# Performance work log

Hardware: AMD Instinct MI355X
Metric: run time of the kernel (lower is better)

Reference implementation:

```python
"""Hybrid decoder layer (Hymba-style parallel head groups).

One trunk layer:
  h  = RMSNorm(x)
  z  = h @ W_in  (one combined projection; columns split between the two mixers)
  A  = causal sliding-window GQA (window 128) with ALiBi bias and per-head sinks
  R  = RWKV-7 time mixing (token-shift lerp, data-dependent decay, generalised delta-rule state)
  x  = x + concat([A, R]) @ W_out
  x  = x + relu(RMSNorm(x) @ W_up)^2 @ W_down
Then a final RMSNorm.

Inputs: x (BATCH, SEQ, D_MODEL) float32 plus per-layer parameters stacked on a leading DEPTH axis.
Output: (BATCH, SEQ, D_MODEL).
"""
import jax, jax.numpy as jnp
from jax import lax

D_MODEL = 1024
BATCH = 16
SEQ = 4096
DEPTH = 1

HEAD_DIM = 64
N_ATTN_HEADS = 8
N_KV_HEADS = 2
GQA_GROUP = N_ATTN_HEADS // N_KV_HEADS
ATTN_WIDTH = N_ATTN_HEADS * HEAD_DIM
KV_WIDTH = N_KV_HEADS * HEAD_DIM
N_RWKV_HEADS = 8
RWKV_WIDTH = N_RWKV_HEADS * HEAD_DIM
MIX_WIDTH = ATTN_WIDTH + RWKV_WIDTH
WINDOW = 128
BLOCK = 128
DECAY_LORA = 64
ICLR_LORA = 64
GATE_LORA = 128
RWKV_SHIFT_WIDTH = 3 * RWKV_WIDTH + DECAY_LORA + ICLR_LORA + GATE_LORA
IN_WIDTH = ATTN_WIDTH + 2 * KV_WIDTH + RWKV_SHIFT_WIDTH
D_FF = 4 * D_MODEL
RMS_EPS = 1e-6
GN_EPS = 64e-5
L2_EPS = 1e-12
NEG_INF = -1e30


def rms_norm(x, g):
    xf = x.astype(jnp.float32)
    y = xf * lax.rsqrt(jnp.mean(xf * xf, axis=-1, keepdims=True) + RMS_EPS)
    return (y * g.astype(jnp.float32)).astype(x.dtype)


def alibi_slopes():
    h = jnp.arange(1, N_ATTN_HEADS + 1, dtype=jnp.float32)
    return jnp.exp2(-8.0 * h / N_ATTN_HEADS)


def sliding_window_attention(q, k, v, sinks):
    B, T = q.shape[0], q.shape[1]
    nb = T // BLOCK
    qb = q.reshape(B, nb, BLOCK, N_KV_HEADS, GQA_GROUP, HEAD_DIM)

    def band(t):
        tp = jnp.pad(t, ((0, 0), (BLOCK, 0), (0, 0), (0, 0)))
        tp = tp.reshape(B, nb + 1, BLOCK, N_KV_HEADS, HEAD_DIM)
        return jnp.concatenate([tp[:, :-1], tp[:, 1:]], axis=2)

    kb, vb = band(k), band(v)
    s = jnp.einsum('bnqkgd,bnskd->bnkgqs', qb, kb).astype(jnp.float32) * (HEAD_DIM ** -0.5)
    qi = jnp.arange(BLOCK)[:, None]
    kj = jnp.arange(2 * BLOCK)[None, :]
    dist = qi - kj + BLOCK
    bias = -alibi_slopes().reshape(N_KV_HEADS, GQA_GROUP, 1, 1) * dist.astype(jnp.float32)
    key_pos = jnp.arange(nb)[:, None] * BLOCK + jnp.arange(2 * BLOCK)[None, :] - BLOCK
    valid = ((dist >= 0) & (dist < WINDOW))[None] & (key_pos >= 0)[:, None, :]
    s = jnp.where(valid[None, :, None, None], s + bias, NEG_INF)
    sink = sinks.astype(jnp.float32).reshape(1, 1, N_KV_HEADS, GQA_GROUP, 1, 1)
    m = jnp.maximum(jnp.max(s, axis=-1, keepdims=True), sink)
    e = jnp.exp(s - m)
    p = e / (jnp.sum(e, axis=-1, keepdims=True) + jnp.exp(sink - m))
    o = jnp.einsum('bnkgqs,bnskd->bnqkgd', p.astype(vb.dtype), vb)
    return o.reshape(B, T, ATTN_WIDTH)


def rwkv7_recurrence(r, w, k, v, a, b):
    B, _, H, N = r.shape

    def step(S, inp):
        rt, wt, kt, vt, at, bt = inp
        sa = jnp.einsum('bhij,bhj->bhi', S, at)
        S = S * wt[:, :, None, :] + sa[..., None] * bt[:, :, None, :] + vt[..., None] * kt[:, :, None, :]
        return S, jnp.einsum('bhij,bhj->bhi', S, rt)

    xs = tuple(jnp.moveaxis(t, 1, 0) for t in (r, w, k, v, a, b))
    S0 = jnp.zeros((B, H, N, N), jnp.float32)
    _, y = lax.scan(step, S0, xs)
    return jnp.moveaxis(y, 0, 1)


def rwkv7_time_mix(xr, xk, xv, xw, xa, xg, w0, w2, a0, a2, g2, k_k, k_a, r_k, ln_w, ln_b):
    out_dtype = xr.dtype
    f = lambda t: t.astype(jnp.float32)
    xr, xk, xv, xw, xa, xg = f(xr), f(xk), f(xv), f(xw), f(xa), f(xg)
    B, T, _ = xr.shape
    heads = lambda t: t.reshape(B, T, N_RWKV_HEADS, HEAD_DIM)
    w_log = -jax.nn.softplus(-(f(w0) + jnp.tanh(xw) @ f(w2))) - 0.5
    decay = jnp.exp(-jnp.exp(w_log))
    a = jax.nn.sigmoid(f(a0) + xa @ f(a2))
    g = jax.nn.sigmoid(xg) @ f(g2)
    kk = heads(xk * f(k_k))
    kk = kk / jnp.maximum(jnp.sqrt(jnp.sum(kk * kk, axis=-1, keepdims=True)), L2_EPS)
    k = xk * (1.0 + (a - 1.0) * f(k_a))
    r_h, k_h, v_h, a_h = heads(xr), heads(k), heads(xv), heads(a)
    y = rwkv7_recurrence(r_h, heads(decay), k_h, v_h, -kk, kk * a_h)
    mu = jnp.mean(y, axis=-1, keepdims=True)
    var = jnp.mean(jnp.square(y - mu), axis=-1, keepdims=True)
    y = ((y - mu) * lax.rsqrt(var + GN_EPS)).reshape(B, T, RWKV_WIDTH) * f(ln_w) + f(ln_b)
    bonus = jnp.sum(r_h * k_h * f(r_k).reshape(N_RWKV_HEADS, HEAD_DIM), axis=-1, keepdims=True) * v_h
    y = (y + bonus.reshape(B, T, RWKV_WIDTH)) * g
    return y.astype(out_dtype)


def setup_inputs(seed: int = 0) -> dict:
    key = jax.random.key(seed)
    ks = jax.random.split(key, 20)
    f32 = jnp.float32
    L = DEPTH

    def nrm(k, shape, scale):
        return jax.random.normal(k, shape, f32) * scale

    return {
        'x': nrm(ks[0], (BATCH, SEQ, D_MODEL), 1.0),
        'attn_norm_g': 1.0 + nrm(ks[1], (L, D_MODEL), 0.02),
        'w_in': nrm(ks[2], (L, D_MODEL, IN_WIDTH), D_MODEL ** -0.5),
        'attn_sinks': nrm(ks[3], (L, N_ATTN_HEADS), 1.0),
        'rwkv_mu': jax.random.uniform(ks[4], (L, RWKV_SHIFT_WIDTH), f32),
        'w0': jax.random.uniform(ks[5], (L, RWKV_WIDTH), f32, -4.0, 0.0),
        'w2': nrm(ks[6], (L, DECAY_LORA, RWKV_WIDTH), 0.5 * DECAY_LORA ** -0.5),
        'a0': nrm(ks[7], (L, RWKV_WIDTH), 0.1),
        'a2': nrm(ks[8], (L, ICLR_LORA, RWKV_WIDTH), ICLR_LORA ** -0.5),
        'g2': nrm(ks[9], (L, GATE_LORA, RWKV_WIDTH), GATE_LORA ** -0.5),
        'k_k': 0.85 + nrm(ks[10], (L, RWKV_WIDTH), 0.02),
        'k_a': 1.0 + nrm(ks[11], (L, RWKV_WIDTH), 0.02),
        'r_k': nrm(ks[12], (L, RWKV_WIDTH), 0.1),
        'ln_x_w': 1.0 + nrm(ks[13], (L, RWKV_WIDTH), 0.02),
        'ln_x_b': nrm(ks[14], (L, RWKV_WIDTH), 0.02),
        'w_out': nrm(ks[15], (L, MIX_WIDTH, D_MODEL), MIX_WIDTH ** -0.5),
        'mlp_norm_g': 1.0 + nrm(ks[16], (L, D_MODEL), 0.02),
        'w_up': nrm(ks[17], (L, D_MODEL, D_FF), D_MODEL ** -0.5),
        'w_down': nrm(ks[18], (L, D_FF, D_MODEL), D_FF ** -0.5),
        'final_norm_g': 1.0 + nrm(ks[19], (D_MODEL,), 0.02),
    }


def reference(x, attn_norm_g, w_in, attn_sinks, rwkv_mu, w0, w2, a0, a2, g2, k_k, k_a, r_k,
              ln_x_w, ln_x_b, w_out, mlp_norm_g, w_up, w_down, final_norm_g):
    B, T, _ = x.shape
    c1 = ATTN_WIDTH
    c2 = c1 + KV_WIDTH
    c3 = c2 + KV_WIDTH
    r1 = RWKV_WIDTH
    r2 = 2 * RWKV_WIDTH
    r3 = 3 * RWKV_WIDTH
    r4 = r3 + DECAY_LORA
    r5 = r4 + ICLR_LORA
    for l in range(DEPTH):
        h = rms_norm(x, attn_norm_g[l])
        z = h @ w_in[l]
        q = z[..., :c1].reshape(B, T, N_ATTN_HEADS, HEAD_DIM)
        ka = z[..., c1:c2].reshape(B, T, N_KV_HEADS, HEAD_DIM)
        va = z[..., c2:c3].reshape(B, T, N_KV_HEADS, HEAD_DIM)
        attn_out = sliding_window_attention(q, ka, va, attn_sinks[l])
        zr = z[..., c3:]
        zr_prev = jnp.pad(zr, ((0, 0), (1, 0), (0, 0)))[:, :-1]
        zs = zr + (zr_prev - zr) * rwkv_mu[l]
        rwkv_out = rwkv7_time_mix(zs[..., :r1], zs[..., r1:r2], zs[..., r2:r3],
                                  zs[..., r3:r4], zs[..., r4:r5], zs[..., r5:],
                                  w0[l], w2[l], a0[l], a2[l], g2[l], k_k[l], k_a[l], r_k[l],
                                  ln_x_w[l], ln_x_b[l])
        x = x + jnp.concatenate([attn_out, rwkv_out], axis=-1) @ w_out[l]
        h = rms_norm(x, mlp_norm_g[l])
        x = x + jnp.square(jax.nn.relu(h @ w_up[l])) @ w_down[l]
    return rms_norm(x, final_norm_g)
```

## Files before the change

kernel.hip:

```cpp
#include <hip/hip_runtime.h>
#include <hip/hip_cooperative_groups.h>
#include <cstdio>
#include <cstdint>
namespace cg = cooperative_groups;
namespace pg8 {
#define PG8_LAS __attribute__((address_space(3)))
typedef unsigned short bf16_t;
typedef short bf16x8 __attribute__((ext_vector_type(8)));
typedef float f32x4 __attribute__((ext_vector_type(4)));
typedef unsigned u32x4 __attribute__((ext_vector_type(4)));
constexpr int BM = 256, BK = 64, HALF = 128, HTB = HALF * BK * 2  , STAGE_BYTES = 8 * HTB, NXCD = 8, WGM = 8;

__host__ __device__ __forceinline__ int lds_byte(int r, int c) { const int st = (r >> 4) * 2 + (c >> 5), rr = r & 15, cc = c & 31, ob = rr * 64 + cc * 2; return st * 1024 + (ob ^ (((ob >> 9) & 1) << 5)); }
__host__ __device__ __forceinline__ void stage_rc(int b, int& R, int& C) { const int st = b / 1024, sb = b % 1024, swz = sb ^ (((sb >> 9) & 1) << 5); R = (st >> 1) * 16 + swz / 64; C = (st & 1) * 32 + (swz % 64) / 2; }
__host__ __device__ __forceinline__ int perm32(int rho) { const int n = rho >> 4, i = rho & 15; return 8 * (i >> 2) + 4 * n + (i & 3); }

struct Unit { int pm, pn; };
struct Gemm { const bf16_t* A; const bf16_t* Bt; int M, N, K; };

struct StaticOrder {
    int nM, nN, nwg, G, c;
    __host__ __device__ void init(int M, int N, int G_, int c_) { nM = M / BM; nN = N / BM; nwg = nM * nN; G = G_; c = c_; }
    __host__ __device__ bool next(int i, Unit& u) const {
        const long L = (long)i * G + c; if (L >= nwg) return false;
        int wgid = (int)L; { const int q = nwg / NXCD, r = nwg % NXCD, xcd = wgid % NXCD, off = wgid / NXCD; wgid = (xcd < r ? xcd * (q + 1) : r * (q + 1) + (xcd - r) * q) + off; }
        const int nig = WGM * nN, gid = wgid / nig, fm = gid * WGM, gsz = (nM - fm) < WGM ? (nM - fm) : WGM;
        u.pm = fm + ((wgid % nig) % gsz); u.pn = (wgid % nig) / gsz; return true;
    }
    __device__ __forceinline__ void a_ready(const Unit&) const {}
    __device__ __forceinline__ void done(const Unit&) const {}
};

__device__ __forceinline__ unsigned cvt_pk_bf16(float lo, float hi) { unsigned r; asm volatile("v_cvt_pk_bf16_f32 %0, %1, %2" : "=v"(r) : "v"(lo), "v"(hi)); return r; }
template <int ACT  > struct EpiBf16 {
    static constexpr bool PERM = true, AFTER_DRAIN = false; static_assert(ACT == 0 || ACT == 2, "EpiBf16: ACT is 0 (none) or 2 (relu squared)");
    bf16_t* O; int ldc; const float* bias; int split_cols; size_t split_stride; float scale0;
    __device__ __forceinline__ void operator()(const f32x4 (&acc)[2][2][4][2], const Unit& u, int wr, int wc, int fr, int fq) const {
        const int row0 = u.pm * BM + wr * 64 + fr; int colt = u.pn * BM; bf16_t* base = O;
        float sc = 1.f; if (split_cols) { const int t = colt / split_cols; base += (size_t)t * split_stride; colt -= t * split_cols; if (t == 0) sc = scale0; }
        const int col0 = colt + wc * 32 + 8 * fq, bcol0 = u.pn * BM + wc * 32 + 8 * fq;
        f32x4 bv[2][2];
#pragma unroll
        for (int bj = 0; bj < 2; ++bj)
#pragma unroll
            for (int n = 0; n < 2; ++n) bv[bj][n] = bias ? *(const f32x4*)(bias + bcol0 + bj * HALF + 4 * n) : (f32x4){0.f, 0.f, 0.f, 0.f};
#pragma unroll
        for (int ai = 0; ai < 2; ++ai)
#pragma unroll
            for (int m = 0; m < 4; ++m) { bf16_t* rowp = base + (size_t)(row0 + ai * HALF + m * 16) * ldc + col0;
#pragma unroll
                for (int bj = 0; bj < 2; ++bj) { f32x4 v0 = acc[ai][bj][m][0] + bv[bj][0], v1 = acc[ai][bj][m][1] + bv[bj][1];
                    if (ACT == 2) { v0 = __builtin_elementwise_max(v0, (f32x4){0.f, 0.f, 0.f, 0.f}); v1 = __builtin_elementwise_max(v1, (f32x4){0.f, 0.f, 0.f, 0.f}); v0 = v0 * v0; v1 = v1 * v1; }
                    v0 = v0 * sc; v1 = v1 * sc; u32x4 w; w.x = cvt_pk_bf16(v0[0], v0[1]); w.y = cvt_pk_bf16(v0[2], v0[3]); w.z = cvt_pk_bf16(v1[0], v1[1]); w.w = cvt_pk_bf16(v1[2], v1[3]);
                    *(u32x4*)(rowp + bj * HALF) = w; } }
    }
};
struct EpiResF32 {
    static constexpr bool PERM = false, AFTER_DRAIN = false;
    const float* base; float* out; int ldc;
    __device__ __forceinline__ void operator()(const f32x4 (&acc)[2][2][4][2], const Unit& u, int wr, int wc, int fr, int fq) const {
        const int col0 = u.pn * BM + wc * 32 + 4 * fq;
#pragma unroll
        for (int ai = 0; ai < 2; ++ai)
#pragma unroll
            for (int m = 0; m < 4; ++m) { const int r = ai * HALF + wr * 64 + m * 16 + fr; const size_t off = (size_t)(u.pm * BM + r) * ldc + col0;
#pragma unroll
                for (int bj = 0; bj < 2; ++bj)
#pragma unroll
                    for (int n = 0; n < 2; ++n) { const f32x4 bs = *(const f32x4*)(base + off + bj * HALF + n * 16); const f32x4 o = bs + acc[ai][bj][m][n]; *(f32x4*)(out + off + bj * HALF + n * 16) = o; }
                if (m & 1) asm volatile("" ::: "memory"); }
    }
};
struct PanelOrder {
    int pm, nN;
    __device__ __forceinline__ bool next(int i, Unit& u) const { if (i >= nN) return false; u.pm = pm; u.pn = i; return true; }
    __device__ __forceinline__ void a_ready(const Unit&) const {}
    __device__ __forceinline__ void done(const Unit&) const {}
};
struct TeamOrder {
    int pm0, pstride, pn0, np, nt;
    __device__ __forceinline__ bool next(int i, Unit& u) const { if (i >= np * nt) return false; u.pm = pm0 + (i / nt) * pstride; u.pn = pn0 + (i % nt); return true; }
    __device__ __forceinline__ void a_ready(const Unit&) const {}
    __device__ __forceinline__ void done(const Unit&) const {}
};
template <class Epi, class Sched, bool ALIGN_EPI = false, bool SP2 = false>
__device__ __forceinline__ void gemm_phase(PG8_LAS unsigned char* lds, const Gemm g, const Sched& S, const Epi& E) {
    int tid_ = threadIdx.x; asm volatile("" : "+v"(tid_));
    const int tid = tid_, wid = __builtin_amdgcn_readfirstlane(tid >> 6), lane = tid & 63, wr = wid >> 2, wc = wid & 3, fr = lane & 15, fq = lane >> 4;
    const int K = g.K, nt = K / BK;
    unsigned voffA[2], voffB[2];
#pragma unroll
    for (int i = 0; i < 2; ++i) { int R, C; stage_rc(tid * 16 + i * 8192, R, C); const int Rb = Epi::PERM ? ((R & ~31) + perm32(R & 31)) : R;
        voffA[i] = (unsigned)(R * K + C) * 2u; voffB[i] = (unsigned)(Rb * K + C) * 2u; }
    const size_t kstep = (size_t)(BK * 2);
    const size_t hstep = (size_t)HALF * K * 2;
    const size_t tstep = 2 * hstep;
    const unsigned ldsw = (unsigned)wid * 1024u;
    const int aoff = lds_byte(wr * 64 + fr, fq * 8), boff = lds_byte(wc * 32 + fr, fq * 8);
#define PG8_SA(b, h) (((b) * 2 + (h)) * HTB)
#define PG8_SB(b, h) ((4 + (b) * 2 + (h)) * HTB)
#define PG8_STAGE(bufoff, gbase, voff) do { _Pragma("unroll") for (int _i = 0; _i < 2; ++_i) \
        __builtin_amdgcn_global_load_lds((const unsigned*)((const char*)(gbase) + (voff)[_i]), (PG8_LAS unsigned*)(lds + (bufoff) + ldsw + _i * 8192), 16, 0, 0); } while (0)
#define PG8_LDA(dst, b, h) do { _Pragma("unroll") for (int m = 0; m < 4; ++m) _Pragma("unroll") for (int k = 0; k < 2; ++k) dst[m][k] = *(const PG8_LAS bf16x8*)(lds + PG8_SA(b, h) + aoff + m * 2048 + k * 1024); } while (0)
#define PG8_LDB(dst, b, h) do { _Pragma("unroll") for (int n = 0; n < 2; ++n) _Pragma("unroll") for (int k = 0; k < 2; ++k) dst[n][k] = *(const PG8_LAS bf16x8*)(lds + PG8_SB(b, h) + boff + n * 2048 + k * 1024); } while (0)
// ... 81 lines not shown
                    for (int n = 0; n < 2; ++n) acc[a][b][m][n] = (f32x4){0.f, 0.f, 0.f, 0.f};
        cur = nxt; cA = nA; cB = nB; ++ui;
        if constexpr (ALIGN_EPI) { if (wr == 1) PG8_BAR; }
    }
    PG8_WAIT_V(0);
    if constexpr (!ALIGN_EPI) { if (wr == 0) PG8_BAR; }
    PG8_BAR;
    if constexpr (Epi::AFTER_DRAIN) { E.fused(acc, cur, wr, wc, fr, fq, lds, wid, lane); S.done(cur); }
#undef PG8_SA
#undef PG8_SB
#undef PG8_STAGE
#undef PG8_LDA
#undef PG8_LDB
#undef PG8_MMA
#undef PG8_WAIT_V
#undef PG8_WAIT_L
#undef PG8_BAR
#undef PG8_SCHED
}
}
#ifndef REP_SCAN
#define REP_SCAN 1
#endif
#ifndef REP_ATTN
#define REP_ATTN 1
#endif
#ifndef REP_HELP
#define REP_HELP 1
#endif
#ifndef REP_P4
#define REP_P4 1
#endif
#ifndef REP_P1
#define REP_P1 1
#endif
#ifndef REP_P2
#define REP_P2 1
#endif
#ifndef REP_CHAIN
#define REP_CHAIN 1
#endif
#ifndef PG8_SP2
#define PG8_SP2 true
#endif
#ifndef PG8_ALIGN
#define PG8_ALIGN true
#endif
constexpr int NWAVES = 8;
constexpr int BATCH = 16, T = 4096, D = 1024, M = BATCH * T;
constexpr int INW = 2560, FF = 4096, NLORA = 1536, KLORA = 256;
constexpr int ZR0 = 768;
constexpr float RMS_EPS = 1e-6f, GN_EPS = 64e-5f;
constexpr size_t MiB = 1u << 20;
constexpr size_t WS_WIN = 2 * MiB, WS_WOUT = 8 * MiB, WS_WUP = 10 * MiB, WS_WDOWN = 18 * MiB, WS_BL = 26 * MiB;
constexpr size_t WS_MIX = 32 * MiB, WS_XN = 160 * MiB, WS_Z = 288 * MiB, WS_ALORA = 608 * MiB, WS_LORA = 640 * MiB, WS_H = 288 * MiB, WS_PB = 832 * MiB, WS_QB = 896 * MiB, WS_END = 960 * MiB;
constexpr int LDS_BYTES = 147456;

#define GAS __attribute__((address_space(1)))
#define LAS __attribute__((address_space(3)))
typedef unsigned short bf16;
typedef unsigned v4u __attribute__((ext_vector_type(4)));
typedef unsigned v2u __attribute__((ext_vector_type(2)));
typedef float f32x4 __attribute__((ext_vector_type(4)));
typedef float f32x2 __attribute__((ext_vector_type(2)));
typedef float f32x16 __attribute__((ext_vector_type(16)));
typedef short bf16x8 __attribute__((ext_vector_type(8)));
typedef short s16x4 __attribute__((ext_vector_type(4)));
#define LDS_WAIT() asm volatile("s_waitcnt lgkmcnt(0)" ::: "memory")
#define VM_WAIT() asm volatile("s_waitcnt vmcnt(0)" ::: "memory")
typedef __bf16 bf16x2_t __attribute__((ext_vector_type(2)));
__device__ __forceinline__ unsigned f2bf(float f) { return (unsigned)__builtin_bit_cast(unsigned short, (__bf16)f); }
__device__ __forceinline__ unsigned pk2(float lo, float hi) { const bf16x2_t v = __builtin_convertvector((f32x2){lo, hi}, bf16x2_t); return __builtin_bit_cast(unsigned, v); }
__device__ __forceinline__ float bf2f(unsigned short b) { return __builtin_bit_cast(float, (unsigned)b << 16); }
__device__ __forceinline__ float bflo(unsigned w) { return __builtin_bit_cast(float, w << 16); }
__device__ __forceinline__ float bfhi(unsigned w) { return __builtin_bit_cast(float, w & 0xffff0000u); }
__device__ __forceinline__ float wave_sum(float v) {
#pragma unroll
    for (int o = 1; o < 64; o <<= 1) v += __shfl_xor(v, o);
    return v;
}
template <int CTRL, int RM = 0xF> __device__ __forceinline__ float dppf(float v) { return __builtin_bit_cast(float, __builtin_amdgcn_update_dpp(0, __builtin_bit_cast(int, v), CTRL, RM, 0xF, true)); }
__device__ __forceinline__ float red16(float v) { v += dppf<0xB1>(v); v += dppf<0x4E>(v); v += dppf<0x141>(v); v += dppf<0x140>(v); return v; }
__device__ __forceinline__ float red4(float v) { v += dppf<0xB1>(v); v += dppf<0x4E>(v); return v; }
__device__ __forceinline__ float red8(float v) { v += dppf<0xB1>(v); v += dppf<0x4E>(v); v += dppf<0x141>(v); return v; }
__device__ __forceinline__ float wsum(float v) {
    v += dppf<0xB1>(v); v += dppf<0x4E>(v); v += dppf<0x141>(v); v += dppf<0x140>(v);
    v += dppf<0x142, 0xA>(v); v += dppf<0x143, 0xC>(v);
    return __builtin_bit_cast(float, __builtin_amdgcn_readlane(__builtin_bit_cast(int, v), 63));
}
__device__ __forceinline__ float sigmoidf_(float x) { return __builtin_amdgcn_rcpf(1.0f + __expf(-x)); }
#define WG_BAR_LDS() do { asm volatile("s_waitcnt lgkmcnt(0)" ::: "memory"); __builtin_amdgcn_s_barrier(); asm volatile("" ::: "memory"); } while (0)
__device__ __forceinline__ void wg_global_sync() { VM_WAIT(); __syncthreads(); __builtin_amdgcn_fence(__ATOMIC_ACQUIRE, "agent"); VM_WAIT(); }

struct Args { const float* in[20]; float* out; unsigned char* ws; };
#define RLX_AGENT __ATOMIC_RELAXED, __HIP_MEMORY_SCOPE_AGENT
#define XB_TMO      128
#define XB_XCNT(j)  (256  + 64 * (j))
#define XB_XSUB(j)  (1280 + 64 * (j))
#define XB_XGEN(j)  (2304 + 64 * (j))
#define XB_TOP      3328
#define XB_TOPGEN   3392
#define XCD_BAR_WORDS 3456
#define XB_SPIN_CAP (1u << 18)

__device__ __forceinline__ unsigned xb_ld(unsigned* p)              { return __hip_atomic_load(p, __ATOMIC_RELAXED, __HIP_MEMORY_SCOPE_AGENT); }
__device__ __forceinline__ unsigned xb_add(unsigned* p, unsigned v) { return __hip_atomic_fetch_add(p, v, __ATOMIC_RELAXED, __HIP_MEMORY_SCOPE_AGENT); }
__device__ __forceinline__ unsigned xb_xcc_id() { return (unsigned)__builtin_amdgcn_s_getreg((3 << 11) | 20) & 0xFu; }
// ... 152 lines not shown
#pragma unroll
        for (int s = 0; s < 4; ++s) qf[s] = *(const GAS bf16x8*)(Z + m * INW + hq * 64 + 16 * s + 8 * hh);
        f32x16 sc[5];
#pragma unroll
        for (int i = 0; i < 5; ++i) {
#pragma unroll
            for (int r = 0; r < 16; ++r) sc[i][r] = 0.f;
#pragma unroll
            for (int s = 0; s < 4; ++s) { const bf16x8 a = *(const LAS bf16x8*)(lds + (32 * (kt0 + i) + q) * AT_KSTR + (16 * s + 8 * hh) * 2); sc[i] = __builtin_amdgcn_mfma_f32_32x32x16_bf16(a, qf[s], sc[i], 0, 0, 0); }
        }
        float mx = -1e30f;
#pragma unroll
        for (int i = 0; i < 5; ++i)
#pragma unroll
            for (int r = 0; r < 16; ++r) { const int kj = 32 * (kt0 + i) + crow(r, hh), dist = qi - kj + 128; const bool valid = (dist >= 0) && (dist < 128) && (nb * 128 - 128 + kj >= 0);
                const float v = valid ? (sc[i][r] * 0.125f - slope * (float)dist) : -1e30f; sc[i][r] = v; mx = fmaxf(mx, v); }
        mx = fmaxf(mx, __shfl_xor(mx, 32)); mx = fmaxf(mx, sink);
        float sum = 0.f;
#pragma unroll
        for (int i = 0; i < 5; ++i)
#pragma unroll
            for (int r = 0; r < 16; ++r) { const float e = __expf(sc[i][r] - mx); sc[i][r] = e; sum += e; }
        sum += __shfl_xor(sum, 32);
        const float inv = 1.0f / (sum + __expf(sink - mx));
        f32x16 o[2];
#pragma unroll
        for (int r = 0; r < 16; ++r) { o[0][r] = 0.f; o[1][r] = 0.f; }
#pragma unroll
        for (int i = 0; i < 5; ++i)
#pragma unroll
            for (int s = 0; s < 2; ++s) {
                v4u pw;
#pragma unroll
                for (int j = 0; j < 4; ++j) pw[j] = pk2(sc[i][8 * s + 2 * j] * inv, sc[i][8 * s + 2 * j + 1] * inv);
                const bf16x8 xs = __builtin_bit_cast(bf16x8, pw);
                const int kb = 32 * (kt0 + i) + 16 * s + 4 * hh;
#pragma unroll
                for (int dt = 0; dt < 2; ++dt) { const LAS unsigned char* vp = lds + AT_VOFF + (dt * 32 + q) * AT_VSTR + kb * 2;
                    const s16x4 lo = *(const LAS s16x4*)vp, hi = *(const LAS s16x4*)(vp + 16);
                    const bf16x8 pa = __builtin_shufflevector(lo, hi, 0, 1, 2, 3, 4, 5, 6, 7);
                    o[dt] = __builtin_amdgcn_mfma_f32_32x32x16_bf16(pa, xs, o[dt], 0, 0, 0); }
            }
        bf16* orow = MIX + m * D + hq * 64 + 4 * hh;
#pragma unroll
        for (int dt = 0; dt < 2; ++dt)
#pragma unroll
            for (int r4 = 0; r4 < 4; ++r4) { v2u w; w.x = pk2(o[dt][4 * r4], o[dt][4 * r4 + 1]); w.y = pk2(o[dt][4 * r4 + 2], o[dt][4 * r4 + 3]); *(GAS v2u*)(orow + dt * 32 + 8 * r4) = w; }
    }
}

constexpr int TC = 16, NCH = T / TC;
constexpr int SC_W = 0, SC_A = TC * 64, SC_B = 2 * TC * 64, SC_K = 3 * TC * 64, SC_R = 4 * TC * 64, SC_V = 5 * TC * 64, SC_G = 6 * TC * 64, SC_BON = 7 * TC * 64, SC_YP = 7 * TC * 64 + 64, SC_BUF = SC_YP + TC * 32 * 4;
static_assert(2 * SC_BUF * 4 <= 131072, "scan LDS");
struct ScanConst { f32x4 mu_r, mu_k, mu_v, w0, a0, kk, ka, rk; };
struct ScanRaw { v2u zr[3], zp[3], lo[3]; float fac; };
__device__ __forceinline__ f32x4 unpack4(v2u p) { return (f32x4){bflo(p.x), bfhi(p.x), bflo(p.y), bfhi(p.y)}; }
__device__ __forceinline__ float sum4(f32x4 v) { return (v.x + v.y) + (v.z + v.w); }
__device__ __forceinline__ void scan_load(ScanRaw& R, const bf16* Z, const bf16* LORA, int b, int h, int t0, int k4, int lane) {
    const int t = 4 * k4 + (lane >> 4), hc = h * 64 + 4 * (lane & 15); const size_t m = (size_t)b * T + t0 + t; const bool hasp = (t0 + t) > 0; R.fac = hasp ? 1.f : 0.f;
    const bf16* zrow = Z + m * INW + ZR0 + hc; const bf16* prow = hasp ? zrow - INW : zrow; const bf16* lrow = LORA + m * NLORA + hc;
#pragma unroll
    for (int j = 0; j < 3; ++j) { R.zr[j] = *(const GAS v2u*)(zrow + 512 * j); R.zp[j] = *(const GAS v2u*)(prow + 512 * j); R.lo[j] = *(const GAS v2u*)(lrow + 512 * j); }
}
__device__ __forceinline__ void scan_store(LAS float* buf, const ScanRaw& R, int k4, int lane, const ScanConst& c) {
    const int t = 4 * k4 + (lane >> 4), cg = lane & 15;
    const f32x4 zr = unpack4(R.zr[0]), zk = unpack4(R.zr[1]), zv = unpack4(R.zr[2]);
    const f32x4 xr = zr + (unpack4(R.zp[0]) * R.fac - zr) * c.mu_r, xk = zk + (unpack4(R.zp[1]) * R.fac - zk) * c.mu_k, xv = zv + (unpack4(R.zp[2]) * R.fac - zv) * c.mu_v;
    const f32x4 lw = unpack4(R.lo[0]) + c.w0, la = unpack4(R.lo[1]) + c.a0, g = unpack4(R.lo[2]);
    f32x4 w, a;
#pragma unroll
    for (int e = 0; e < 4; ++e) { w[e] = __expf(-0.60653066f * sigmoidf_(lw[e])); a[e] = sigmoidf_(la[e]); }
    const f32x4 kkr = xk * c.kk; const float ss = red16(sum4(kkr * kkr)); const f32x4 kk = kkr * __builtin_amdgcn_rsqf(fmaxf(ss, 1e-24f));
    const f32x4 k = xk * (1.f + (a - 1.f) * c.ka);
    const float bon = red16(sum4(xr * k * c.rk));
    *(LAS f32x4*)(buf + SC_W + t * 64 + 4 * cg) = w; *(LAS f32x4*)(buf + SC_A + t * 64 + 4 * cg) = -kk; *(LAS f32x4*)(buf + SC_B + t * 64 + 4 * cg) = kk * a; *(LAS f32x4*)(buf + SC_K + t * 64 + 4 * cg) = k;
    *(LAS f32x4*)(buf + SC_R + t * 64 + 4 * cg) = xr; *(LAS f32x4*)(buf + SC_V + t * 64 + 4 * cg) = xv; *(LAS f32x4*)(buf + SC_G + t * 64 + 4 * cg) = g; if (cg == 0) buf[SC_BON + t] = bon;
}
__device__ __forceinline__ void scan_output(const LAS float* buf, float* Y, bf16* PB, bf16* QB, int b, int h, int half, int t0, int k4, int lane, f32x2 lnw2, f32x2 lnb2) {
    const int t = 4 * k4 + (lane >> 4), cg = lane & 15, row = half * 32 + 2 * cg; const size_t m = (size_t)b * T + t0 + t;
    const LAS f32x4* yp = (const LAS f32x4*)(buf + SC_YP + (t * 32 + 2 * cg) * 4);
    f32x2 y; y.x = sum4(yp[0]); y.y = sum4(yp[1]);
    const f32x2 v = *(const LAS f32x2*)(buf + SC_V + t * 64 + row), g = *(const LAS f32x2*)(buf + SC_G + t * 64 + row);
    const float bon = buf[SC_BON + t];
    const f32x2 P = g * lnw2, Q = (lnb2 + v * bon) * g;
    const size_t off = m * 512 + h * 64 + row;
    *(GAS f32x2*)(Y + off) = y; *(GAS unsigned*)(PB + off) = pk2(P.x, P.y); *(GAS unsigned*)(QB + off) = pk2(Q.x, Q.y);
}
struct ScanOps { f32x4 a, w, b, k, r; float v0, v1; };
__device__ __forceinline__ void scan_ops_load(ScanOps& o, const LAS float* buf, int t, int slice, int vrow) {
    o.a = *(const LAS f32x4*)(buf + SC_A + t * 64 + slice * 4); o.w = *(const LAS f32x4*)(buf + SC_W + t * 64 + slice * 4); o.b = *(const LAS f32x4*)(buf + SC_B + t * 64 + slice * 4);
    o.k = *(const LAS f32x4*)(buf + SC_K + t * 64 + slice * 4); o.r = *(const LAS f32x4*)(buf + SC_R + t * 64 + slice * 4);
    o.v0 = buf[SC_V + t * 64 + vrow]; o.v1 = buf[SC_V + t * 64 + vrow + 16];
}
__device__ __forceinline__ void scan_steps(LAS float* buf, f32x2 (&S0)[2], f32x2 (&S1)[2], int slice, int rq, int vrow) {
    ScanOps cur; scan_ops_load(cur, buf, 0, slice, vrow);
    float yp0 = 0.f, yp1 = 0.f;
#pragma unroll
    for (int t = 0; t < TC; ++t) {
        ScanOps nxt; if (t + 1 < TC) scan_ops_load(nxt, buf, t + 1, slice, vrow);
        __builtin_amdgcn_sched_barrier(0);
        const f32x2 a[2] = {cur.a.xy, cur.a.zw}, w[2] = {cur.w.xy, cur.w.zw}, bb[2] = {cur.b.xy, cur.b.zw}, k[2] = {cur.k.xy, cur.k.zw}, r[2] = {cur.r.xy, cur.r.zw};
        const f32x2 d0 = S0[0] * a[0] + S0[1] * a[1], d1 = S1[0] * a[0] + S1[1] * a[1];
        float e0 = d0.x + d0.y, e1 = d1.x + d1.y;
        e0 += dppf<0xB1>(e0); e1 += dppf<0xB1>(e1); yp0 += dppf<0xB1>(yp0); yp1 += dppf<0xB1>(yp1);
        e0 += dppf<0x4E>(e0); e1 += dppf<0x4E>(e1); yp0 += dppf<0x4E>(yp0); yp1 += dppf<0x4E>(yp1);
        e0 += dppf<0x141>(e0); e1 += dppf<0x141>(e1);
        if (t > 0) { buf[SC_YP + ((t - 1) * 32 + rq) * 4 + (slice >> 2)] = yp0; buf[SC_YP + ((t - 1) * 32 + rq + 16) * 4 + (slice >> 2)] = yp1; }
        e0 += dppf<0x140>(e0); e1 += dppf<0x140>(e1);
        const f32x2 sa0v = {e0, e0}, sa1v = {e1, e1}, v0v = {cur.v0, cur.v0}, v1v = {cur.v1, cur.v1};
#pragma unroll
        for (int q = 0; q < 2; ++q) { S0[q] = S0[q] * w[q] + (sa0v * bb[q] + v0v * k[q]); S1[q] = S1[q] * w[q] + (sa1v * bb[q] + v1v * k[q]); }
        const f32x2 y0 = S0[0] * r[0] + S0[1] * r[1], y1 = S1[0] * r[0] + S1[1] * r[1];
        yp0 = y0.x + y0.y; yp1 = y1.x + y1.y;
        __builtin_amdgcn_sched_barrier(0);
        if (t + 1 < TC) cur = nxt;
    }
    yp0 = red4(yp0); yp1 = red4(yp1);
    buf[SC_YP + ((TC - 1) * 32 + rq) * 4 + (slice >> 2)] = yp0; buf[SC_YP + ((TC - 1) * 32 + rq + 16) * 4 + (slice >> 2)] = yp1;
}
__device__ __forceinline__ void scan_unit(LAS float* lds, const bf16* Z, const bf16* LORA, float* Y, bf16* PB, bf16* QB, const Args& args, int b, int h, int half) {
    const int tid = threadIdx.x, wid = __builtin_amdgcn_readfirstlane(tid >> 6), lane = tid & 63;
    __syncthreads();
    if (wid < 4) {
        const int slice = tid & 15, rq = tid >> 4, vrow = half * 32 + rq;
        f32x2 S0[2], S1[2];
#pragma unroll
        for (int q = 0; q < 2; ++q) { S0[q] = (f32x2){0.f, 0.f}; S1[q] = (f32x2){0.f, 0.f}; }
        WG_BAR_LDS();
        for (int ch = 0; ch < NCH; ++ch) { scan_steps(lds + (ch & 1) * SC_BUF, S0, S1, slice, rq, vrow); WG_BAR_LDS(); }
    } else {
        const int k4 = wid - 4, hc4 = h * 64 + 4 * (lane & 15), row = h * 64 + half * 32 + 2 * (lane & 15);
        ScanConst c; c.mu_r = *(const GAS f32x4*)(args.in[4] + hc4); c.mu_k = *(const GAS f32x4*)(args.in[4] + 512 + hc4); c.mu_v = *(const GAS f32x4*)(args.in[4] + 1024 + hc4); c.w0 = *(const GAS f32x4*)(args.in[5] + hc4); c.a0 = *(const GAS f32x4*)(args.in[7] + hc4);
        c.kk = *(const GAS f32x4*)(args.in[10] + hc4); c.ka = *(const GAS f32x4*)(args.in[11] + hc4); c.rk = *(const GAS f32x4*)(args.in[12] + hc4);
        const f32x2 lnw2 = *(const GAS f32x2*)(args.in[13] + row), lnb2 = *(const GAS f32x2*)(args.in[14] + row);
        ScanRaw Re, Ro; scan_load(Re, Z, LORA, b, h, 0, k4, lane); scan_store(lds, Re, k4, lane, c); scan_load(Ro, Z, LORA, b, h, TC, k4, lane); scan_load(Re, Z, LORA, b, h, 2 * TC, k4, lane);
        WG_BAR_LDS();
        for (int ch = 0; ch < NCH; ch += 2) {
            {
                LAS float* oth = lds + SC_BUF;
                if (ch > 0) scan_output(oth, Y, PB, QB, b, h, half, (ch - 1) * TC, k4, lane, lnw2, lnb2);
                scan_store(oth, Ro, k4, lane, c);
                if (ch + 3 < NCH) scan_load(Ro, Z, LORA, b, h, (ch + 3) * TC, k4, lane);
                WG_BAR_LDS();
            }
            {
                LAS float* oth = lds;
                scan_output(oth, Y, PB, QB, b, h, half, ch * TC, k4, lane, lnw2, lnb2);
                if (ch + 2 < NCH) { scan_store(oth, Re, k4, lane, c); if (ch + 4 < NCH) scan_load(Re, Z, LORA, b, h, (ch + 4) * TC, k4, lane); }
                WG_BAR_LDS();
            }
        }
        scan_output(lds + ((NCH - 1) & 1) * SC_BUF, Y, PB, QB, b, h, half, (NCH - 1) * TC, k4, lane, lnw2, lnb2);
    }
    __syncthreads();
}
__device__ __forceinline__ void rwkv_post_panel(const float* Y, const bf16* PB, const bf16* QB, bf16* MIX, int pm, int wave, int lane) {
    const int tsub = lane >> 4, cg = lane & 15;
    for (int j0 = 0; j0 < 64; j0 += 4) {
        f32x4 y[4]; v2u p[4], q[4];
#pragma unroll
        for (int u = 0; u < 4; ++u) { const size_t off = (size_t)(pm * 256 + (j0 + u) * 4 + tsub) * 512 + wave * 64 + 4 * cg; y[u] = *(const GAS f32x4*)(Y + off); p[u] = *(const GAS v2u*)(PB + off); q[u] = *(const GAS v2u*)(QB + off); }
#pragma unroll
        for (int u = 0; u < 4; ++u) { const size_t m = (size_t)(pm * 256 + (j0 + u) * 4 + tsub);
            const float mean = red16(sum4(y[u])) * (1.f / 64.f); const f32x4 d = y[u] - mean; const float var = red16(sum4(d * d)) * (1.f / 64.f);
            const f32x4 o = d * __builtin_amdgcn_rsqf(var + GN_EPS) * unpack4(p[u]) + unpack4(q[u]);
            v2u pw; pw.x = pk2(o[0], o[1]); pw.y = pk2(o[2], o[3]);
            *(GAS v2u*)(MIX + m * D + 512 + wave * 64 + 4 * cg) = pw; }
    }
}

__global__ void __launch_bounds__(NWAVES * 64, 2) mk_fwd(Args args) {
    extern __shared__ __attribute__((aligned(16))) unsigned char lds_raw[];
    LAS unsigned char* lds = (LAS unsigned char*)lds_raw;
    cg::grid_group grid = cg::this_grid();
    volatile LAS unsigned* bar_st = (volatile LAS unsigned*)(lds + 131072 + 64);
    if (threadIdx.x == 0) { bar_st[0] = 0u; bar_st[1] = 0u; }
    __syncthreads();
    const int tid = threadIdx.x, lane = tid & 63, wave = __builtin_amdgcn_readfirstlane(tid >> 6);
    const int G = gridDim.x, bx = blockIdx.x;
    unsigned char* ws = args.ws;
    const float* x = args.in[0]; float* out = args.out;
    bf16* WIN = (bf16*)(ws + WS_WIN); bf16* WOUT = (bf16*)(ws + WS_WOUT); bf16* WUP = (bf16*)(ws + WS_WUP); bf16* WDOWN = (bf16*)(ws + WS_WDOWN); bf16* BL = (bf16*)(ws + WS_BL);
    bf16* MIX = (bf16*)(ws + WS_MIX); float* Yb = (float*)(ws + WS_XN); bf16* PB = (bf16*)(ws + WS_PB); bf16* QB = (bf16*)(ws + WS_QB); bf16* XN = (bf16*)(ws + WS_XN); bf16* Zb = (bf16*)(ws + WS_Z); bf16* AL = (bf16*)(ws + WS_ALORA); bf16* LORA = (bf16*)(ws + WS_LORA); bf16* HB = (bf16*)(ws + WS_H);

    {
        LAS float* scr = (LAS float*)(lds + wave * 16384);
        const int gw = bx * NWAVES + wave, NGW = G * NWAVES;
        constexpr int I_IN = (D / 64) * (INW / 32), I_OUT = (D / 64) * (D / 32), I_UP = (D / 64) * (FF / 32), I_DN = (FF / 64) * (D / 32);
        constexpr int NITEMS = I_IN + I_OUT + I_UP + I_DN;
        for (int it = gw; it < NITEMS; it += NGW) {
            int r = it;
            if (r < I_IN) { p0_transpose_item(args.in[2], D, INW, WIN, scr, r, lane); continue; } r -= I_IN;
            if (r < I_OUT) { p0_transpose_item(args.in[15], D, D, WOUT, scr, r, lane); continue; } r -= I_OUT;
            if (r < I_UP) { p0_transpose_item(args.in[17], D, FF, WUP, scr, r, lane); continue; } r -= I_UP;
            p0_transpose_item(args.in[18], FF, D, WDOWN, scr, r, lane);
        }
        if (bx == 0) for (int i = tid; i < 32768; i += NWAVES * 64) ((unsigned*)ws)[i] = 0u;
        for (int idx = bx * (NWAVES * 64) + tid; idx < NLORA * KLORA; idx += G * NWAVES * 64) {
            const int n = idx / KLORA, k = idx % KLORA; float v = 0.f;
            if (n < 512) { if (k < 64) v = args.in[6][k * 512 + n]; }
            else if (n < 1024) { if (k >= 64 && k < 128) v = args.in[8][(k - 64) * 512 + (n - 512)]; }
            else { if (k >= 128) v = args.in[9][(k - 128) * 512 + (n - 1024)]; }
            BL[idx] = (bf16)f2bf(v);
        }
        for (int m = gw * 4; m < M; m += NGW * 4) rms_rows_to_bf16<4>(x + (size_t)m * D, D, args.in[1], XN + (size_t)m * D, D, lane);
    }
    grid.sync();
    const XcdBarrier xbar = xcd_barrier_post((unsigned*)ws + 16384, bar_st);
    for (int rep_ = 0; rep_ < REP_P1; ++rep_) {
        pg8::Gemm g{XN, WIN, M, INW, D};
        const int pr = (bx >> 3) & 1, pbase = (bx & ~8);
        pg8::TeamOrder S{pbase, 8, pr * 5, 2, 5};
        pg8::EpiBf16<0> E{Zb, INW, nullptr, 0, 0, 1.f};
        pg8::gemm_phase<pg8::EpiBf16<0>, pg8::TeamOrder, PG8_ALIGN, PG8_SP2>(lds, g, S, E);
    }
    xcd_barrier(xbar);
    if (bx < M / 256) { const int pm = bx;
        for (int r = wave * 4; r < 256; r += NWAVES * 4) {
#pragma unroll
            for (int q = 0; q < 4; ++q) lora_in_row(Zb, args.in[4], AL, pm * 256 + r + q, lane); }
        wg_global_sync();
        pg8::Gemm g{AL, BL, M, NLORA, KLORA}; pg8::PanelOrder S{pm, NLORA / 256};
        pg8::EpiBf16<0> E{LORA, NLORA, nullptr, 0, 0, 1.f};
#ifndef NO_P1B
        pg8::gemm_phase<pg8::EpiBf16<0>, pg8::PanelOrder, PG8_ALIGN, PG8_SP2>(lds, g, S, E);
#endif
    }
    xcd_barrier(xbar);
    {
        for (int u = bx; u < BATCH * 32 * 2; u += G) attn_unit(lds, Zb, MIX, args.in[3], u >> 6, (u >> 1) & 31, u & 1);
        for (int u = bx; u < BATCH * 16; u += G) scan_unit((LAS float*)lds, Zb, LORA, Yb, PB, QB, args, u >> 4, (u >> 1) & 7, u & 1);
    }
    xcd_barrier(xbar);
    if (bx < M / 256) { const int pm = bx;
        const int xq = bx & 7, role = (bx >> 3) & 3, q = bx >> 5, tp0 = q * 32 + xq; unsigned* tcnt = (unsigned*)ws + (size_t)(q * 8 + xq) * 256;
        rwkv_post_panel(Yb, PB, QB, MIX, pm, wave, lane);
        team_barrier(tcnt, 4u);
        { pg8::Gemm g{MIX, WOUT, M, D, D}; pg8::TeamOrder S{tp0, 8, role, 4, 1}; pg8::EpiResF32 E{x, out, D};
          pg8::gemm_phase<pg8::EpiResF32, pg8::TeamOrder, PG8_ALIGN, PG8_SP2>(lds, g, S, E); }
        team_barrier(tcnt + 32, 4u);
        for (int r = wave * 4; r < 256; r += NWAVES * 4) rms_rows_to_bf16<4>(out + (size_t)(pm * 256 + r) * D, D, args.in[16], XN + (size_t)(pm * 256 + r) * D, D, lane);
        team_barrier(tcnt + 64, 4u);
        { pg8::Gemm g{XN, WUP, M, FF, D}; pg8::TeamOrder S{tp0, 8, role * 4, 4, 4}; pg8::EpiBf16<2> E{HB, FF, nullptr, 0, 0, 1.f};
          pg8::gemm_phase<pg8::EpiBf16<2>, pg8::TeamOrder, PG8_ALIGN, PG8_SP2>(lds, g, S, E); }
        team_barrier(tcnt + 96, 4u);
        { pg8::Gemm g{HB, WDOWN, M, D, FF}; pg8::TeamOrder S{tp0, 8, role, 4, 1}; pg8::EpiResF32 E{out, out, D};
          pg8::gemm_phase<pg8::EpiResF32, pg8::TeamOrder, PG8_ALIGN, PG8_SP2>(lds, g, S, E); }
        team_barrier(tcnt + 128, 4u);
        for (int r = wave * 4; r < 256; r += NWAVES * 4) rms_rows_inplace<4>(out + (size_t)(pm * 256 + r) * D, D, args.in[19], lane);
    }
}

extern "C" void kernel_launch(void* const* d_in, const int* in_sizes, int n_in, void* d_out, int out_size, void* d_ws, size_t ws_size, hipStream_t stream) {
    static int grid = 0;
    if (grid == 0) {
        if (n_in != 20 || in_sizes[0] != M * D || out_size != M * D || ws_size < WS_END) { fprintf(stderr, "kernel_launch: unexpected shapes (n_in %d, in0 %d, out %d, ws %zu)\n", n_in, n_in > 0 ? in_sizes[0] : -1, out_size, ws_size); grid = -1; return; }
        int dev = 0, cus = 0, per_cu = 0;
        if (hipGetDevice(&dev) != hipSuccess || hipDeviceGetAttribute(&cus, hipDeviceAttributeMultiprocessorCount, dev) != hipSuccess) { grid = -1; return; }
        if (hipFuncSetAttribute((const void*)mk_fwd, hipFuncAttributeMaxDynamicSharedMemorySize, LDS_BYTES) != hipSuccess) { fprintf(stderr, "kernel_launch: hipFuncSetAttribute failed\n"); grid = -1; return; }
        if (hipOccupancyMaxActiveBlocksPerMultiprocessor(&per_cu, (const void*)mk_fwd, NWAVES * 64, LDS_BYTES) != hipSuccess || per_cu < 1) { fprintf(stderr, "kernel_launch: occupancy query says %d\n", per_cu); (void)hipGetLastError(); per_cu = 1; }
        if (cus < M / 256) { fprintf(stderr, "kernel_launch: needs >= 256 CUs\n"); grid = -1; return; }
        grid = M / 256;
    }
    if (grid < 0) return;
    Args a{};
    for (int i = 0; i < 20; ++i) a.in[i] = (const float*)d_in[i];
    a.out = (float*)d_out; a.ws = (unsigned char*)d_ws;
    void* kargs[] = {&a};
    hipError_t e = hipLaunchCooperativeKernel((const void*)mk_fwd, dim3(grid), dim3(NWAVES * 64), kargs, LDS_BYTES, stream);
    if (e != hipSuccess) fprintf(stderr, "kernel_launch: cooperative launch failed: %s (grid %d)\n", hipGetErrorString(e), grid);
}
```

Baseline: 2.555 ms.

## Move RWKV decay/ICLR sigmoid into LoRA GEMM epilogue and rescale scan by cumulative decay

The LoRA GEMM epilogue now adds the w0/a0 biases, applies the sigmoids and computes a per-16-row chunk cumulative log-decay with DPP row prefix sums. The scan prologue then folds the decay into rescaled a/b/k/r vectors using exp of the cumulative log-decay. The inner recurrence drops the per-step elementwise decay multiply, and the state is multiplied by the chunk total decay once at the end. This shortens the serial scan critical path and moves transcendental work into the parallel epilogue. In exchange the cumulative log-decay is stored in bf16 and exp(-L) can grow large within a chunk, which adds precision risk.

```diff
diff --git a/kernel.hip b/kernel.hip
--- a/kernel.hip
+++ b/kernel.hip
@@ -32,8 +32,10 @@
 };
 
 __device__ __forceinline__ unsigned cvt_pk_bf16(float lo, float hi) { unsigned r; asm volatile("v_cvt_pk_bf16_f32 %0, %1, %2" : "=v"(r) : "v"(lo), "v"(hi)); return r; }
+template <int N> __device__ __forceinline__ float row_shr_add(float x) { return x + __builtin_bit_cast(float, __builtin_amdgcn_update_dpp(0, __builtin_bit_cast(int, x), 0x110 + N, 0xF, 0xF, true)); }
+__device__ __forceinline__ float row_prefix16(float x) { x = row_shr_add<1>(x); x = row_shr_add<2>(x); x = row_shr_add<4>(x); x = row_shr_add<8>(x); return x; }
 template <int ACT  > struct EpiBf16 {
-    static constexpr bool PERM = true, AFTER_DRAIN = false; static_assert(ACT == 0 || ACT == 2, "EpiBf16: ACT is 0 (none) or 2 (relu squared)");
+    static constexpr bool PERM = true, AFTER_DRAIN = false; static_assert(ACT == 0 || ACT == 2 || ACT == 3, "EpiBf16: ACT is 0 (none), 2 (relu squared) or 3 (RWKV LoRA heads: column tiles 0-1 cumulative log-decay per 16-row chunk, 2-3 sigmoid, 4-5 identity)");
     bf16_t* O; int ldc; const float* bias; int split_cols; size_t split_stride; float scale0;
     __device__ __forceinline__ void operator()(const f32x4 (&acc)[2][2][4][2], const Unit& u, int wr, int wc, int fr, int fq) const {
         const int row0 = u.pm * BM + wr * 64 + fr; int colt = u.pn * BM; bf16_t* base = O;
@@ -50,6 +52,12 @@
             for (int m = 0; m < 4; ++m) { bf16_t* rowp = base + (size_t)(row0 + ai * HALF + m * 16) * ldc + col0;
 #pragma unroll
                 for (int bj = 0; bj < 2; ++bj) { f32x4 v0 = acc[ai][bj][m][0] + bv[bj][0], v1 = acc[ai][bj][m][1] + bv[bj][1];
+                    if (ACT == 3) { if (u.pn < 4) { const float sc3 = u.pn < 2 ? -0.60653066f : 1.0f;
+#pragma unroll
+                        for (int e = 0; e < 4; ++e) { v0[e] = sc3 * __builtin_amdgcn_rcpf(1.0f + __expf(-v0[e])); v1[e] = sc3 * __builtin_amdgcn_rcpf(1.0f + __expf(-v1[e])); }
+                        if (u.pn < 2) {
+#pragma unroll
+                            for (int e = 0; e < 4; ++e) { v0[e] = row_prefix16(v0[e]); v1[e] = row_prefix16(v1[e]); } } } }
                     if (ACT == 2) { v0 = __builtin_elementwise_max(v0, (f32x4){0.f, 0.f, 0.f, 0.f}); v1 = __builtin_elementwise_max(v1, (f32x4){0.f, 0.f, 0.f, 0.f}); v0 = v0 * v0; v1 = v1 * v1; }
                     v0 = v0 * sc; v1 = v1 * sc; u32x4 w; w.x = cvt_pk_bf16(v0[0], v0[1]); w.y = cvt_pk_bf16(v0[2], v0[3]); w.z = cvt_pk_bf16(v1[0], v1[1]); w.w = cvt_pk_bf16(v1[2], v1[3]);
                     *(u32x4*)(rowp + bj * HALF) = w; } }
@@ -237,7 +245,7 @@
 constexpr int ZR0 = 768;
 constexpr float RMS_EPS = 1e-6f, GN_EPS = 64e-5f;
 constexpr size_t MiB = 1u << 20;
-constexpr size_t WS_WIN = 2 * MiB, WS_WOUT = 8 * MiB, WS_WUP = 10 * MiB, WS_WDOWN = 18 * MiB, WS_BL = 26 * MiB;
+constexpr size_t WS_WIN = 2 * MiB, WS_WOUT = 8 * MiB, WS_WUP = 10 * MiB, WS_WDOWN = 18 * MiB, WS_BL = 26 * MiB, WS_LB = 27 * MiB;
 constexpr size_t WS_MIX = 32 * MiB, WS_XN = 160 * MiB, WS_Z = 288 * MiB, WS_ALORA = 608 * MiB, WS_LORA = 640 * MiB, WS_H = 288 * MiB, WS_PB = 832 * MiB, WS_QB = 896 * MiB, WS_END = 960 * MiB;
 constexpr int LDS_BYTES = 147456;
 
@@ -496,29 +504,32 @@
 constexpr int TC = 16, NCH = T / TC;
 constexpr int SC_W = 0, SC_A = TC * 64, SC_B = 2 * TC * 64, SC_K = 3 * TC * 64, SC_R = 4 * TC * 64, SC_V = 5 * TC * 64, SC_G = 6 * TC * 64, SC_BON = 7 * TC * 64, SC_YP = 7 * TC * 64 + 64, SC_BUF = SC_YP + TC * 32 * 4;
 static_assert(2 * SC_BUF * 4 <= 131072, "scan LDS");
-struct ScanConst { f32x4 mu_r, mu_k, mu_v, w0, a0, kk, ka, rk; };
-struct ScanRaw { v2u zr[3], zp[3], lo[3]; float fac; };
+struct ScanConst { f32x4 mu_r, mu_k, mu_v, kk, ka, rk; };
+struct ScanRaw { v2u zr[3], zp[3], lo[3], lp; float fac, fac2; };
 __device__ __forceinline__ f32x4 unpack4(v2u p) { return (f32x4){bflo(p.x), bfhi(p.x), bflo(p.y), bfhi(p.y)}; }
 __device__ __forceinline__ float sum4(f32x4 v) { return (v.x + v.y) + (v.z + v.w); }
 __device__ __forceinline__ void scan_load(ScanRaw& R, const bf16* Z, const bf16* LORA, int b, int h, int t0, int k4, int lane) {
     const int t = 4 * k4 + (lane >> 4), hc = h * 64 + 4 * (lane & 15); const size_t m = (size_t)b * T + t0 + t; const bool hasp = (t0 + t) > 0; R.fac = hasp ? 1.f : 0.f;
+    const bool inchunk = t > 0; R.fac2 = inchunk ? 1.f : 0.f;
     const bf16* zrow = Z + m * INW + ZR0 + hc; const bf16* prow = hasp ? zrow - INW : zrow; const bf16* lrow = LORA + m * NLORA + hc;
 #pragma unroll
     for (int j = 0; j < 3; ++j) { R.zr[j] = *(const GAS v2u*)(zrow + 512 * j); R.zp[j] = *(const GAS v2u*)(prow + 512 * j); R.lo[j] = *(const GAS v2u*)(lrow + 512 * j); }
+    R.lp = *(const GAS v2u*)(inchunk ? lrow - NLORA : lrow);
 }
 __device__ __forceinline__ void scan_store(LAS float* buf, const ScanRaw& R, int k4, int lane, const ScanConst& c) {
     const int t = 4 * k4 + (lane >> 4), cg = lane & 15;
     const f32x4 zr = unpack4(R.zr[0]), zk = unpack4(R.zr[1]), zv = unpack4(R.zr[2]);
     const f32x4 xr = zr + (unpack4(R.zp[0]) * R.fac - zr) * c.mu_r, xk = zk + (unpack4(R.zp[1]) * R.fac - zk) * c.mu_k, xv = zv + (unpack4(R.zp[2]) * R.fac - zv) * c.mu_v;
-    const f32x4 lw = unpack4(R.lo[0]) + c.w0, la = unpack4(R.lo[1]) + c.a0, g = unpack4(R.lo[2]);
-    f32x4 w, a;
-#pragma unroll
-    for (int e = 0; e < 4; ++e) { w[e] = __expf(-0.60653066f * sigmoidf_(lw[e])); a[e] = sigmoidf_(la[e]); }
+    const f32x4 L = unpack4(R.lo[0]), Lp = unpack4(R.lp) * R.fac2, a = unpack4(R.lo[1]), g = unpack4(R.lo[2]);
+    f32x4 eP, ePm, eN;
+#pragma unroll
+    for (int e = 0; e < 4; ++e) { eP[e] = __expf(L[e]); ePm[e] = __expf(Lp[e]); eN[e] = __builtin_amdgcn_rcpf(eP[e]); }
     const f32x4 kkr = xk * c.kk; const float ss = red16(sum4(kkr * kkr)); const f32x4 kk = kkr * __builtin_amdgcn_rsqf(fmaxf(ss, 1e-24f));
     const f32x4 k = xk * (1.f + (a - 1.f) * c.ka);
     const float bon = red16(sum4(xr * k * c.rk));
-    *(LAS f32x4*)(buf + SC_W + t * 64 + 4 * cg) = w; *(LAS f32x4*)(buf + SC_A + t * 64 + 4 * cg) = -kk; *(LAS f32x4*)(buf + SC_B + t * 64 + 4 * cg) = kk * a; *(LAS f32x4*)(buf + SC_K + t * 64 + 4 * cg) = k;
-    *(LAS f32x4*)(buf + SC_R + t * 64 + 4 * cg) = xr; *(LAS f32x4*)(buf + SC_V + t * 64 + 4 * cg) = xv; *(LAS f32x4*)(buf + SC_G + t * 64 + 4 * cg) = g; if (cg == 0) buf[SC_BON + t] = bon;
+    *(LAS f32x4*)(buf + SC_A + t * 64 + 4 * cg) = -(kk * ePm); *(LAS f32x4*)(buf + SC_B + t * 64 + 4 * cg) = kk * a * eN; *(LAS f32x4*)(buf + SC_K + t * 64 + 4 * cg) = k * eN;
+    *(LAS f32x4*)(buf + SC_R + t * 64 + 4 * cg) = xr * eP; *(LAS f32x4*)(buf + SC_V + t * 64 + 4 * cg) = xv; *(LAS f32x4*)(buf + SC_G + t * 64 + 4 * cg) = g; if (cg == 0) buf[SC_BON + t] = bon;
+    if (t == TC - 1) *(LAS f32x4*)(buf + SC_W + 4 * cg) = eP;
 }
 __device__ __forceinline__ void scan_output(const LAS float* buf, float* Y, bf16* PB, bf16* QB, int b, int h, int half, int t0, int k4, int lane, f32x2 lnw2, f32x2 lnb2) {
     const int t = 4 * k4 + (lane >> 4), cg = lane & 15, row = half * 32 + 2 * cg; const size_t m = (size_t)b * T + t0 + t;
@@ -530,20 +541,21 @@
     const size_t off = m * 512 + h * 64 + row;
     *(GAS f32x2*)(Y + off) = y; *(GAS unsigned*)(PB + off) = pk2(P.x, P.y); *(GAS unsigned*)(QB + off) = pk2(Q.x, Q.y);
 }
-struct ScanOps { f32x4 a, w, b, k, r; float v0, v1; };
+struct ScanOps { f32x4 a, b, k, r; float v0, v1; };
 __device__ __forceinline__ void scan_ops_load(ScanOps& o, const LAS float* buf, int t, int slice, int vrow) {
-    o.a = *(const LAS f32x4*)(buf + SC_A + t * 64 + slice * 4); o.w = *(const LAS f32x4*)(buf + SC_W + t * 64 + slice * 4); o.b = *(const LAS f32x4*)(buf + SC_B + t * 64 + slice * 4);
+    o.a = *(const LAS f32x4*)(buf + SC_A + t * 64 + slice * 4); o.b = *(const LAS f32x4*)(buf + SC_B + t * 64 + slice * 4);
     o.k = *(const LAS f32x4*)(buf + SC_K + t * 64 + slice * 4); o.r = *(const LAS f32x4*)(buf + SC_R + t * 64 + slice * 4);
     o.v0 = buf[SC_V + t * 64 + vrow]; o.v1 = buf[SC_V + t * 64 + vrow + 16];
 }
 __device__ __forceinline__ void scan_steps(LAS float* buf, f32x2 (&S0)[2], f32x2 (&S1)[2], int slice, int rq, int vrow) {
     ScanOps cur; scan_ops_load(cur, buf, 0, slice, vrow);
+    const f32x4 pc = *(const LAS f32x4*)(buf + SC_W + slice * 4);
     float yp0 = 0.f, yp1 = 0.f;
 #pragma unroll
     for (int t = 0; t < TC; ++t) {
         ScanOps nxt; if (t + 1 < TC) scan_ops_load(nxt, buf, t + 1, slice, vrow);
         __builtin_amdgcn_sched_barrier(0);
-        const f32x2 a[2] = {cur.a.xy, cur.a.zw}, w[2] = {cur.w.xy, cur.w.zw}, bb[2] = {cur.b.xy, cur.b.zw}, k[2] = {cur.k.xy, cur.k.zw}, r[2] = {cur.r.xy, cur.r.zw};
+        const f32x2 a[2] = {cur.a.xy, cur.a.zw}, bb[2] = {cur.b.xy, cur.b.zw}, k[2] = {cur.k.xy, cur.k.zw}, r[2] = {cur.r.xy, cur.r.zw};
         const f32x2 d0 = S0[0] * a[0] + S0[1] * a[1], d1 = S1[0] * a[0] + S1[1] * a[1];
         float e0 = d0.x + d0.y, e1 = d1.x + d1.y;
         e0 += dppf<0xB1>(e0); e1 += dppf<0xB1>(e1); yp0 += dppf<0xB1>(yp0); yp1 += dppf<0xB1>(yp1);
@@ -553,12 +565,13 @@
         e0 += dppf<0x140>(e0); e1 += dppf<0x140>(e1);
         const f32x2 sa0v = {e0, e0}, sa1v = {e1, e1}, v0v = {cur.v0, cur.v0}, v1v = {cur.v1, cur.v1};
 #pragma unroll
-        for (int q = 0; q < 2; ++q) { S0[q] = S0[q] * w[q] + (sa0v * bb[q] + v0v * k[q]); S1[q] = S1[q] * w[q] + (sa1v * bb[q] + v1v * k[q]); }
+        for (int q = 0; q < 2; ++q) { S0[q] = S0[q] + sa0v * bb[q] + v0v * k[q]; S1[q] = S1[q] + sa1v * bb[q] + v1v * k[q]; }
         const f32x2 y0 = S0[0] * r[0] + S0[1] * r[1], y1 = S1[0] * r[0] + S1[1] * r[1];
         yp0 = y0.x + y0.y; yp1 = y1.x + y1.y;
         __builtin_amdgcn_sched_barrier(0);
         if (t + 1 < TC) cur = nxt;
     }
+    S0[0] *= pc.xy; S0[1] *= pc.zw; S1[0] *= pc.xy; S1[1] *= pc.zw;
     yp0 = red4(yp0); yp1 = red4(yp1);
     buf[SC_YP + ((TC - 1) * 32 + rq) * 4 + (slice >> 2)] = yp0; buf[SC_YP + ((TC - 1) * 32 + rq + 16) * 4 + (slice >> 2)] = yp1;
 }
@@ -574,7 +587,7 @@
         for (int ch = 0; ch < NCH; ++ch) { scan_steps(lds + (ch & 1) * SC_BUF, S0, S1, slice, rq, vrow); WG_BAR_LDS(); }
     } else {
         const int k4 = wid - 4, hc4 = h * 64 + 4 * (lane & 15), row = h * 64 + half * 32 + 2 * (lane & 15);
-        ScanConst c; c.mu_r = *(const GAS f32x4*)(args.in[4] + hc4); c.mu_k = *(const GAS f32x4*)(args.in[4] + 512 + hc4); c.mu_v = *(const GAS f32x4*)(args.in[4] + 1024 + hc4); c.w0 = *(const GAS f32x4*)(args.in[5] + hc4); c.a0 = *(const GAS f32x4*)(args.in[7] + hc4);
+        ScanConst c; c.mu_r = *(const GAS f32x4*)(args.in[4] + hc4); c.mu_k = *(const GAS f32x4*)(args.in[4] + 512 + hc4); c.mu_v = *(const GAS f32x4*)(args.in[4] + 1024 + hc4);
         c.kk = *(const GAS f32x4*)(args.in[10] + hc4); c.ka = *(const GAS f32x4*)(args.in[11] + hc4); c.rk = *(const GAS f32x4*)(args.in[12] + hc4);
         const f32x2 lnw2 = *(const GAS f32x2*)(args.in[13] + row), lnb2 = *(const GAS f32x2*)(args.in[14] + row);
         ScanRaw Re, Ro; scan_load(Re, Z, LORA, b, h, 0, k4, lane); scan_store(lds, Re, k4, lane, c); scan_load(Ro, Z, LORA, b, h, TC, k4, lane); scan_load(Re, Z, LORA, b, h, 2 * TC, k4, lane);
@@ -624,7 +637,7 @@
     const int G = gridDim.x, bx = blockIdx.x;
     unsigned char* ws = args.ws;
     const float* x = args.in[0]; float* out = args.out;
-    bf16* WIN = (bf16*)(ws + WS_WIN); bf16* WOUT = (bf16*)(ws + WS_WOUT); bf16* WUP = (bf16*)(ws + WS_WUP); bf16* WDOWN = (bf16*)(ws + WS_WDOWN); bf16* BL = (bf16*)(ws + WS_BL);
+    bf16* WIN = (bf16*)(ws + WS_WIN); bf16* WOUT = (bf16*)(ws + WS_WOUT); bf16* WUP = (bf16*)(ws + WS_WUP); bf16* WDOWN = (bf16*)(ws + WS_WDOWN); bf16* BL = (bf16*)(ws + WS_BL); float* LB = (float*)(ws + WS_LB);
     bf16* MIX = (bf16*)(ws + WS_MIX); float* Yb = (float*)(ws + WS_XN); bf16* PB = (bf16*)(ws + WS_PB); bf16* QB = (bf16*)(ws + WS_QB); bf16* XN = (bf16*)(ws + WS_XN); bf16* Zb = (bf16*)(ws + WS_Z); bf16* AL = (bf16*)(ws + WS_ALORA); bf16* LORA = (bf16*)(ws + WS_LORA); bf16* HB = (bf16*)(ws + WS_H);
 
     {
@@ -647,6 +660,7 @@
             else { if (k >= 128) v = args.in[9][(k - 128) * 512 + (n - 1024)]; }
             BL[idx] = (bf16)f2bf(v);
         }
+        for (int idx = bx * (NWAVES * 64) + tid; idx < NLORA; idx += G * NWAVES * 64) LB[idx] = idx < 512 ? args.in[5][idx] : (idx < 1024 ? args.in[7][idx - 512] : 0.f);
         for (int m = gw * 4; m < M; m += NGW * 4) rms_rows_to_bf16<4>(x + (size_t)m * D, D, args.in[1], XN + (size_t)m * D, D, lane);
     }
     grid.sync();
@@ -665,9 +679,9 @@
             for (int q = 0; q < 4; ++q) lora_in_row(Zb, args.in[4], AL, pm * 256 + r + q, lane); }
         wg_global_sync();
         pg8::Gemm g{AL, BL, M, NLORA, KLORA}; pg8::PanelOrder S{pm, NLORA / 256};
-        pg8::EpiBf16<0> E{LORA, NLORA, nullptr, 0, 0, 1.f};
+        pg8::EpiBf16<3> E{LORA, NLORA, LB, 0, 0, 1.f};
 #ifndef NO_P1B
-        pg8::gemm_phase<pg8::EpiBf16<0>, pg8::PanelOrder, PG8_ALIGN, PG8_SP2>(lds, g, S, E);
+        pg8::gemm_phase<pg8::EpiBf16<3>, pg8::PanelOrder, PG8_ALIGN, PG8_SP2>(lds, g, S, E);
 #endif
     }
     xcd_barrier(xbar);
```

Result: no change. 2.553 ms (median of 2 runs) (-0.1%).
